# Kernel optimization log

Measured on AMD Instinct MI355X. Metric: run time of the kernel, lower is better.

## Reference

```python
import jax, jax.numpy as jnp
from jax import lax
import numpy as np

D_MODEL = 1024
BATCH = 4
SEQ = 4096
DEPTH = 2

GRID_W = 64
CTX_LEN = 256
HEAD_DIM = 64
ROPE_BASE = 10000.0
EPS = 1e-6
NEG = -1e30
A_Q_HEADS = D_MODEL // (2 * HEAD_DIM)
A_KV_HEADS = 2
WINDOW = 128
BLOCK = 128
B_DV = 128
B_DK = 64
B_HEADS = D_MODEL // (2 * B_DV)
GATE_RANK = 16
GATE_TAU = 16.0
GLA_CHUNK = 64
C_HEADS = D_MODEL // HEAD_DIM
NA_ROWS = 8
NA_COLS = 16
NA_QCOLS = 16
NA_KCOLS = 32
D_FF = -(-8 * D_MODEL // (3 * 256)) * 256

A_Q = A_Q_HEADS * HEAD_DIM
A_KV = A_KV_HEADS * HEAD_DIM
B_QK = B_HEADS * B_DK
B_V = B_HEADS * B_DV
AB_SIZES = (A_Q, A_KV, A_KV, B_QK, B_QK, B_V, B_V, GATE_RANK, GATE_RANK)
AB_SPLITS = [int(s) for s in np.cumsum(AB_SIZES)[:-1]]
AB_IN = int(sum(AB_SIZES))
AB_OUT = A_Q + B_V
N_EVEN = (DEPTH + 1) // 2
N_ODD = DEPTH // 2


def rms_norm(x, g):
    xf = x.astype(jnp.float32)
    y = xf * lax.rsqrt(jnp.mean(xf * xf, axis=-1, keepdims=True) + EPS)
    return (y * g.astype(jnp.float32)).astype(x.dtype)


def to_heads(t, n):
    b, s, _ = t.shape
    return t.reshape(b, s, n, -1).transpose(0, 2, 1, 3)


def from_heads(t):
    b, n, s, d = t.shape
    return t.transpose(0, 2, 1, 3).reshape(b, s, n * d)


def axial_angles(T):
    nf = HEAD_DIM // 4
    inv = ROPE_BASE ** (-jnp.arange(nf, dtype=jnp.float32) / nf)
    t = jnp.arange(T)
    row = (t // GRID_W).astype(jnp.float32)
    col = (t % GRID_W).astype(jnp.float32)
    return row[:, None] * inv[None, :], col[:, None] * inv[None, :]


def rope_2d(t, ang_r, ang_c):
    half = t.shape[-1] // 2
    def rot(u, ang):
        u1, u2 = jnp.split(u, 2, axis=-1)
        cos = jnp.cos(ang).astype(u.dtype)
        sin = jnp.sin(ang).astype(u.dtype)
        return jnp.concatenate([u1 * cos - u2 * sin, u2 * cos + u1 * sin], axis=-1)
    return jnp.concatenate([rot(t[..., :half], ang_r), rot(t[..., half:], ang_c)], axis=-1)


def window_attention(q, k, v, qc, kc, vc, sink, need_ctx):
    b, hq, T, dh = q.shape
    hkv = k.shape[1]
    g = hq // hkv
    nb = T // BLOCK
    scale = dh ** -0.5
    qb = q.reshape(b, hkv, g, nb, BLOCK, dh)

    def band(t):
        tp = jnp.pad(t, ((0, 0), (0, 0), (BLOCK, BLOCK), (0, 0))).reshape(b, hkv, nb + 2, BLOCK, dh)
        return jnp.concatenate([tp[:, :, :-2], tp[:, :, 1:-1], tp[:, :, 2:]], axis=3)

    kb, vb = band(k), band(v)
    s_loc = jnp.einsum('bhgnqd,bhnkd->bhgnqk', qb, kb).astype(jnp.float32) * scale
    qpos = jnp.arange(nb)[:, None] * BLOCK + jnp.arange(BLOCK)[None, :]
    kpos = (jnp.arange(nb)[:, None] - 1) * BLOCK + jnp.arange(3 * BLOCK)[None, :]
    valid = ((jnp.abs(qpos[:, :, None] - kpos[:, None, :]) <= WINDOW)
             & (kpos >= 0)[:, None, :] & (kpos < T)[:, None, :])
    s_loc = jnp.where(valid, s_loc, NEG)
    s_ctx = jnp.einsum('bhgnqd,bhld->bhgnql', qb, kc).astype(jnp.float32) * scale
    sink_f = sink.astype(jnp.float32).reshape(1, hkv, g, 1, 1, 1)
    sink_l = jnp.broadcast_to(sink_f, s_loc.shape[:-1] + (1,))
    p = jax.nn.softmax(jnp.concatenate([s_loc, s_ctx, sink_l], axis=-1), axis=-1)
    nk = 3 * BLOCK
    L = kc.shape[2]
    o = (jnp.einsum('bhgnqk,bhnkd->bhgnqd', p[..., :nk].astype(v.dtype), vb)
         + jnp.einsum('bhgnql,bhld->bhgnqd', p[..., nk:nk + L].astype(v.dtype), vc))
    o = o.reshape(b, hq, T, dh)
    oc = None
    if need_ctx:
        qcb = qc.reshape(b, hkv, g, L, dh)
        sc = jnp.einsum('bhgqd,bhkd->bhgqk', qcb, kc).astype(jnp.float32) * scale
        sink_c = jnp.broadcast_to(sink.astype(jnp.float32).reshape(1, hkv, g, 1, 1), sc.shape[:-1] + (1,))
        pc = jax.nn.softmax(jnp.concatenate([sc, sink_c], axis=-1), axis=-1)
        oc = jnp.einsum('bhgqk,bhkd->bhgqd', pc[..., :L].astype(vc.dtype), vc).reshape(b, hq, L, dh)
    return o, oc


def gla_chunked(q, k, v, log_a, s0):
    b, h, T, dk = q.shape
    dv = v.shape[-1]
    n = T // GLA_CHUNK
    r = lambda t: t.reshape(b, h, n, GLA_CHUNK, t.shape[-1])
    q, k, v, la = r(q), r(k), r(v), r(log_a)
    cum = jnp.cumsum(la, axis=3)
    cum_last = cum[:, :, :, -1:, :]
    qg = q * jnp.exp(cum)
    kg = k * jnp.exp(-cum)
    kd = k * jnp.exp(cum_last - cum)
    causal = jnp.tril(jnp.ones((GLA_CHUNK, GLA_CHUNK), dtype=bool))
    att = jnp.where(causal, jnp.einsum('bhncd,bhnsd->bhncs', qg, kg), 0.0)
    o = jnp.einsum('bhncs,bhnsv->bhncv', att, v)
    ds = jnp.einsum('bhncd,bhncv->bhndv', kd, v)
    decay = jnp.exp(cum_last[:, :, :, 0, :])

    def step(s, inp):
        dcy, d = inp
        return dcy[..., None] * s + d, s

    s_fin, s_in = lax.scan(step, s0, (jnp.moveaxis(decay, 2, 0), jnp.moveaxis(ds, 2, 0)))
    s_in = jnp.moveaxis(s_in, 0, 2)
    o = o + jnp.einsum('bhncd,bhndv->bhncv', qg, s_in)
    return o.reshape(b, h, T, dv), s_fin


def gla_final_state(k, v, log_a):
    cum = jnp.cumsum(log_a, axis=2)
    kd = k * jnp.exp(cum[:, :, -1:, :] - cum)
    return jnp.einsum('bhtd,bhtv->bhdv', kd, v)


def bidir_gla(q, k, v, lf, lb, qc, kc, vc, lfc, lbc, need_ctx):
    flip = lambda t: t[:, :, ::-1]
    b, h, _, dk = q.shape
    dv = v.shape[-1]
    oc = None
    if need_ctx:
        zero = jnp.zeros((b, h, dk, dv), jnp.float32)
        oc_f, sc_f = gla_chunked(qc, kc, vc, lfc, zero)
        oc_b, sc_b = gla_chunked(flip(qc), flip(kc), flip(vc), flip(lbc), zero)
        oc = oc_f + flip(oc_b)
    else:
        sc_f = gla_final_state(kc, vc, lfc)
        sc_b = gla_final_state(flip(kc), flip(vc), flip(lbc))
    o_f, _ = gla_chunked(q, k, v, lf, sc_f)
    o_b, _ = gla_chunked(flip(q), flip(k), flip(v), flip(lb), sc_b)
    return o_f + flip(o_b), oc


def parallel_window_gla(hl, hc, w_in, w_out, sink, gf_w, gf_b, gb_w, gb_b, norm_g, ang_r, ang_c, need_ctx):
    def project(h):
        aq, ak, av, bq, bk, bv, bo, rf, rb = jnp.split(h @ w_in, AB_SPLITS, axis=-1)
        log_f = jax.nn.log_sigmoid((rf @ gf_w + gf_b).astype(jnp.float32)) / GATE_TAU
        log_b = jax.nn.log_sigmoid((rb @ gb_w + gb_b).astype(jnp.float32)) / GATE_TAU
        a = (to_heads(aq, A_Q_HEADS), to_heads(ak, A_KV_HEADS), to_heads(av, A_KV_HEADS))
        g = (to_heads(bq, B_HEADS).astype(jnp.float32) * B_DK ** -0.5,
             to_heads(bk, B_HEADS).astype(jnp.float32),
             to_heads(bv, B_HEADS).astype(jnp.float32),
             to_heads(log_f, B_HEADS), to_heads(log_b, B_HEADS))
        return a, g, bo

    (aq, ak, av), (bq, bk, bv, lf, lb), bo = project(hl)
    (aqc, akc, avc), (bqc, bkc, bvc, lfc, lbc), boc = project(hc)
    aq = rope_2d(aq, ang_r, ang_c)
    ak = rope_2d(ak, ang_r, ang_c)
    oa, oac = window_attention(aq, ak, av, aqc, akc, avc, sink, need_ctx)
    ob, obc = bidir_gla(bq, bk, bv, lf, lb, bqc, bkc, bvc, lfc, lbc, need_ctx)

    def gla_out(o, og):
        o = o * lax.rsqrt(jnp.mean(o * o, axis=-1, keepdims=True) + EPS)
        o = o * norm_g.astype(jnp.float32).reshape(B_HEADS, 1, B_DV)
        return from_heads(o).astype(og.dtype) * jax.nn.silu(og)

    yl = jnp.concatenate([from_heads(oa), gla_out(ob, bo)], axis=-1) @ w_out
    yc = None
    if need_ctx:
        yc = jnp.concatenate([from_heads(oac), gla_out(obc, boc)], axis=-1) @ w_out
    return yl, yc


def neighbourhood_attention(q, k, v, kc, vc, rel_bias):
    b, h, T, dh = q.shape
    rows = T // GRID_W
    kh = min(NA_ROWS, rows)
    scale = dh ** -0.5
    n_seg = GRID_W // NA_QCOLS
    kg = k.reshape(b, h, rows, GRID_W, dh)
    vg = v.reshape(b, h, rows, GRID_W, dh)
    qcol = np.arange(GRID_W).reshape(n_seg, NA_QCOLS)
    cs = np.clip(qcol - NA_COLS // 2, 0, GRID_W - NA_COLS)
    seg_start = np.clip(np.arange(n_seg) * NA_QCOLS - NA_COLS // 2, 0, GRID_W - NA_KCOLS)
    keycol = seg_start[:, None] + np.arange(NA_KCOLS)[None, :]
    col_ok = (keycol[:, None, :] >= cs[:, :, None]) & (keycol[:, None, :] < cs[:, :, None] + NA_COLS)
    col_off = np.clip(keycol[:, None, :] - qcol[:, :, None] + NA_COLS - 1, 0, 2 * NA_COLS - 2)
    bias_cols = rel_bias.astype(jnp.float32)[:, :, col_off]
    col_ok = jnp.asarray(col_ok)[:, :, None, :]

    def row_block(args):
        r, q_row = args
        rs = jnp.clip(r - kh // 2, 0, rows - kh)
        k_seg = lax.dynamic_slice_in_dim(kg, rs, kh, axis=2)[:, :, :, keycol]
        v_seg = lax.dynamic_slice_in_dim(vg, rs, kh, axis=2)[:, :, :, keycol]
        q_seg = q_row.reshape(b, h, n_seg, NA_QCOLS, dh)
        s = jnp.einsum('bhjqd,bhrjkd->bhjqrk', q_seg, k_seg).astype(jnp.float32) * scale
        row_off = rs + jnp.arange(kh) - r + NA_ROWS - 1
        bias = bias_cols[:, row_off].transpose(0, 2, 3, 1, 4)
        s = jnp.where(col_ok, s + bias[None], NEG)
        s_loc = s.reshape(b, h, n_seg, NA_QCOLS, kh * NA_KCOLS)
        s_ctx = jnp.einsum('bhjqd,bhld->bhjql', q_seg, kc).astype(jnp.float32) * scale
        p = jax.nn.softmax(jnp.concatenate([s_loc, s_ctx], axis=-1), axis=-1)
        nloc = kh * NA_KCOLS
        p_loc = p[..., :nloc].reshape(b, h, n_seg, NA_QCOLS, kh, NA_KCOLS).astype(v.dtype)
        o = (jnp.einsum('bhjqrk,bhrjkd->bhjqd', p_loc, v_seg)
             + jnp.einsum('bhjql,bhld->bhjqd', p[..., nloc:].astype(vc.dtype), vc))
        return o.reshape(b, h, GRID_W, dh)

    q_rows = jnp.moveaxis(q.reshape(b, h, rows, GRID_W, dh), 2, 0)
    out = lax.map(row_block, (jnp.arange(rows), q_rows))
    return jnp.moveaxis(out, 0, 2).reshape(b, h, T, dh)


def neighbourhood_mixer(hl, hc, w_in, w_out, rel_bias, need_ctx):
    q, k, v = [to_heads(t, C_HEADS) for t in jnp.split(hl @ w_in, 3, axis=-1)]
    qc, kc, vc = [to_heads(t, C_HEADS) for t in jnp.split(hc @ w_in, 3, axis=-1)]
    yl = from_heads(neighbourhood_attention(q, k, v, kc, vc, rel_bias)) @ w_out
    yc = None
    if need_ctx:
        sc = jnp.einsum('bhqd,bhkd->bhqk', qc, kc).astype(jnp.float32) * HEAD_DIM ** -0.5
        pc = jax.nn.softmax(sc, axis=-1).astype(vc.dtype)
        yc = from_heads(jnp.einsum('bhqk,bhkd->bhqd', pc, vc)) @ w_out
    return yl, yc
# ... rest of the reference not shown
```

## Files before the change

kernel.hip:

```cpp
#include <hip/hip_runtime.h>
#include <hip/hip_cooperative_groups.h>
#include <cstdio>
#include <cstdint>
namespace cg = cooperative_groups;
namespace pg8 {
#define PG8_LAS __attribute__((address_space(3)))
typedef unsigned short bf16_t;
typedef short bf16x8 __attribute__((ext_vector_type(8)));
typedef float f32x4 __attribute__((ext_vector_type(4)));
typedef unsigned u32x4 __attribute__((ext_vector_type(4)));
constexpr int BM = 256, BK = 64, HALF = 128, HTB = HALF * BK * 2  , STAGE_BYTES = 8 * HTB, NXCD = 8, WGM = 8;

__host__ __device__ __forceinline__ int lds_byte(int r, int c) { const int st = (r >> 4) * 2 + (c >> 5), rr = r & 15, cc = c & 31, ob = rr * 64 + cc * 2; return st * 1024 + (ob ^ (((ob >> 9) & 1) << 5)); }
__host__ __device__ __forceinline__ void stage_rc(int b, int& R, int& C) { const int st = b / 1024, sb = b % 1024, swz = sb ^ (((sb >> 9) & 1) << 5); R = (st >> 1) * 16 + swz / 64; C = (st & 1) * 32 + (swz % 64) / 2; }
__host__ __device__ __forceinline__ int perm32(int rho) { const int n = rho >> 4, i = rho & 15; return 8 * (i >> 2) + 4 * n + (i & 3); }

struct Unit { int pm, pn; };
struct Gemm { const bf16_t* A; const bf16_t* Bt; int M, N, K; };

struct StaticOrder {
    int nM, nN, nwg, G, c;
    __host__ __device__ void init(int M, int N, int G_, int c_) { nM = M / BM; nN = N / BM; nwg = nM * nN; G = G_; c = c_; }
    __host__ __device__ bool next(int i, Unit& u) const {
        const long L = (long)i * G + c; if (L >= nwg) return false;
// ... 318 lines not shown
#pragma unroll
                for (int w = 0; w < 8; ++w) t += red[(w * 5 + s) * 64 + l];
                const int c2 = (u % 96) * 64 + l;
                ((float*)(ws + WS_MOD))[(size_t)(layer * 5 + s) * 6144 + c2] = t + a.in[I_BMOD][layer * 6144 + c2]; }
            __syncthreads();
        }
        __syncthreads();
    }
    LAS float* scr = (LAS float*)(lds + wave * 16384);
    const int gw = blockIdx.x * NWAVES + wave, NGW = gridDim.x * NWAVES;
    constexpr int I_1 = 16 * 73, I_2 = 16 * 32, I_3 = 16 * 176, I_4 = 44 * 32, I_5 = 16 * 96, I_6 = 16 * 32;
    constexpr int NITEMS = I_1 + I_2 + 2 * I_3 + 2 * I_4 + I_5 + I_6;
    for (int it = gw; it < NITEMS; it += NGW) {
        int r = it;
        if (r < I_1) { xpose_plain(a.in[I_ABWI], 1024, 2336, (bf16*)(ws + WS_WABI), r, scr, lane); continue; } r -= I_1;
        if (r < I_2) { xpose_plain(a.in[I_ABWO], 1024, 1024, (bf16*)(ws + WS_WABO), r, scr, lane); continue; } r -= I_2;
        if (r < I_3) { xpose_ffnin(a.in[I_WFI], (bf16*)(ws + WS_WFI), r, scr, lane); continue; } r -= I_3;
        if (r < I_3) { xpose_ffnin(a.in[I_WFI] + (size_t)1024 * 5632, (bf16*)(ws + WS_WFI) + (size_t)5632 * 1024, r, scr, lane); continue; } r -= I_3;
        if (r < I_4) { xpose_plain(a.in[I_WFO], FF, 1024, (bf16*)(ws + WS_WFO), r, scr, lane); continue; } r -= I_4;
        if (r < I_4) { xpose_plain(a.in[I_WFO] + (size_t)FF * 1024, FF, 1024, (bf16*)(ws + WS_WFO) + (size_t)1024 * FF, r, scr, lane); continue; } r -= I_4;
        if (r < I_5) { xpose_plain(a.in[I_NAWI], 1024, 3072, (bf16*)(ws + WS_WNI), r, scr, lane); continue; } r -= I_5;
        xpose_plain(a.in[I_NAWO], 1024, 1024, (bf16*)(ws + WS_WNO), r, scr, lane);
    }
    { u32x4* z = (u32x4*)((bf16*)(ws + WS_WABI) + (size_t)2336 * 1024); const u32x4 zero = {0u, 0u, 0u, 0u};
      for (int i = blockIdx.x * NTHR + tid; i < 224 * 128; i += gridDim.x * NTHR) z[i] = zero; }
}

DI void row_op(const float* xsrc, const bf16* y, const float* gpost, const float* gate, float* xdst,
               const float* gpre, const float* shift, const float* scale, bf16* hdst, int lane) {
    f32x4 v[4];
#pragma unroll
    for (int j = 0; j < 4; ++j) v[j] = *((const f32x4*)xsrc + lane + 64 * j);
    if (y) {
        f32x4 yv[4]; float s = 0.f;
#pragma unroll
        for (int j = 0; j < 4; ++j) { const u32x2 w = *((const u32x2*)y + lane + 64 * j);
            yv[j] = (f32x4){__uint_as_float(w.x << 16), __uint_as_float(w.x & 0xffff0000u), __uint_as_float(w.y << 16), __uint_as_float(w.y & 0xffff0000u)};
            s += (yv[j].x * yv[j].x + yv[j].y * yv[j].y) + (yv[j].z * yv[j].z + yv[j].w * yv[j].w); }
        const float rstd = __builtin_amdgcn_rsqf(wave_sum(s) * (1.0f / D) + EPS);
#pragma unroll
        for (int j = 0; j < 4; ++j) { const f32x4 gp = *((const f32x4*)gpost + lane + 64 * j), gt = *((const f32x4*)gate + lane + 64 * j);
            v[j] = v[j] + gt * (yv[j] * rstd * gp); }
    }
    if (xdst) {
#pragma unroll
        for (int j = 0; j < 4; ++j) *((f32x4*)xdst + lane + 64 * j) = v[j];
    }
    if (hdst) {
        float s = 0.f;
#pragma unroll
        for (int j = 0; j < 4; ++j) s += (v[j].x * v[j].x + v[j].y * v[j].y) + (v[j].z * v[j].z + v[j].w * v[j].w);
        const float rstd = __builtin_amdgcn_rsqf(wave_sum(s) * (1.0f / D) + EPS);
#pragma unroll
        for (int j = 0; j < 4; ++j) { const f32x4 gp = *((const f32x4*)gpre + lane + 64 * j), sh = *((const f32x4*)shift + lane + 64 * j), sc = *((const f32x4*)scale + lane + 64 * j);
            const f32x4 h = v[j] * rstd * gp * (sc + 1.0f) + sh;
            u32x2 w; w.x = pk2(h.x, h.y); w.y = pk2(h.z, h.w);
            *((u32x2*)hdst + lane + 64 * j) = w; }
    }
}
DI void phase_rows(const Args& a, int mode, int layer, int lane, int wave) {
    unsigned char* ws = a.ws;
    const float* MOD = (const float*)(ws + WS_MOD);
    bf16* H = (bf16*)(ws + WS_HO); const bf16* YF = (const bf16*)(ws + WS_YF); float* XC = (float*)(ws + WS_XC);
    const int gw = blockIdx.x * NWAVES + wave, NGW = gridDim.x * NWAVES;
    const int nrows = (layer == 0) ? MT : NLAT;
    for (int m = gw; m < nrows; m += NGW) {
        const bool lat = m < NLAT; const int s = lat ? (m >> 12) : 4;
        const float* mod = MOD + (size_t)(layer * 5 + s) * 6144;
        float* xcur = lat ? a.out + (size_t)m * D : XC + (size_t)(m - NLAT) * D;
        if (mode == 0) {
            const float* xin = lat ? a.in[I_X] + (size_t)m * D : a.in[I_CTX] + (size_t)(m - NLAT) * D;
            row_op(xin, nullptr, nullptr, nullptr, nullptr, a.in[I_GMPRE], mod, mod + 1024, H + (size_t)m * D, lane);
        } else if (mode == 1) {
            const float* xin = (layer == 0) ? (lat ? a.in[I_X] + (size_t)m * D : a.in[I_CTX] + (size_t)(m - NLAT) * D) : xcur;
            row_op(xin, YF + (size_t)m * D, a.in[I_GMPOST] + layer * D, mod + 2048, xcur, a.in[I_GFPRE] + layer * D, mod + 3072, mod + 4096, H + (size_t)m * D, lane);
        } else {
            if (layer == 0) { const float* mod1 = MOD + (size_t)(5 + s) * 6144;
                row_op(xcur, YF + (size_t)m * D, a.in[I_GFPOST], mod + 5120, xcur, a.in[I_GMPRE] + D, mod1, mod1 + 1024, H + (size_t)m * D, lane); }
            else row_op(xcur, YF + (size_t)m * D, a.in[I_GFPOST] + D, mod + 5120, xcur, nullptr, nullptr, nullptr, nullptr, lane);
        }
    }
}

struct KVFrag { bf16x8 kf[2][2]; bf16x8 vf[4]; };
DI void kv_load(KVFrag& f, const bf16* kp, int kld, const bf16* vp, int vld, int fr, int fq) {
#pragma unroll
    for (int h = 0; h < 2; ++h)
#pragma unroll
        for (int ks = 0; ks < 2; ++ks) f.kf[h][ks] = *(const bf16x8*)(kp + (size_t)((fr >> 2) * 8 + h * 4 + (fr & 3)) * kld + ks * 32 + fq * 8);
#pragma unroll
    for (int nt = 0; nt < 4; ++nt) f.vf[nt] = *(const bf16x8*)(vp + (size_t)(nt * 16 + fr) * vld + fq * 8);
}
template <int MODE>
DI void attn_one(f32x4 (&o)[4], float& mrun, float& lrun, const bf16x8 (&qf)[2], const KVFrag& f, float sc2, int d0, unsigned okmask, const float (&bias)[8]) {
    f32x4 s0 = {0.f, 0.f, 0.f, 0.f}, s1 = {0.f, 0.f, 0.f, 0.f};
    s0 = MFMA16(f.kf[0][0], qf[0], s0); s0 = MFMA16(f.kf[0][1], qf[1], s0);
    s1 = MFMA16(f.kf[1][0], qf[0], s1); s1 = MFMA16(f.kf[1][1], qf[1], s1);
    float sv[8] = {s0[0], s0[1], s0[2], s0[3], s1[0], s1[1], s1[2], s1[3]};
    float mx = -1e30f;
#pragma unroll
    for (int i = 0; i < 8; ++i) {
        float t = sv[i] * sc2;
        if (MODE == 1) { const int dd = d0 - i; t = (dd >= -128 && dd <= 128) ? t : -1e30f; }
        if (MODE == 2) { t = ((okmask >> i) & 1u) ? t + bias[i] : -1e30f; }
        sv[i] = t; mx = fmaxf(mx, t);
    }
    mx = fmaxf(mx, __shfl_xor(mx, 16)); mx = fmaxf(mx, __shfl_xor(mx, 32));
    const float mn = fmaxf(mrun, mx), alpha = fast_exp2(mrun - mn);
    float p[8], ps = 0.f;
#pragma unroll
    for (int i = 0; i < 8; ++i) { p[i] = fast_exp2(sv[i] - mn); ps += p[i]; }
    ps += __shfl_xor(ps, 16); ps += __shfl_xor(ps, 32);
    lrun = lrun * alpha + ps; mrun = mn;
    const bf16x8 pf = pack8(p);
#pragma unroll
    for (int nt = 0; nt < 4; ++nt) { o[nt] = o[nt] * alpha; o[nt] = MFMA16(f.vf[nt], pf, o[nt]); }
}
DI void attn_store1(const f32x4 (&o)[4], float lrun, bf16* op, int fq) {
    const float inv = 1.0f / lrun;
#pragma unroll
    for (int nt = 0; nt < 4; ++nt) { u32x2 w; w.x = pk2(o[nt][0] * inv, o[nt][1] * inv); w.y = pk2(o[nt][2] * inv, o[nt][3] * inv);
        *(u32x2*)(op + nt * 16 + fq * 4) = w; }
}

DI void window_attn_tile(const Args& a, int wt, int lane) {
    const bf16* P = (const bf16*)(a.ws + WS_P); const bf16* VtA = (const bf16*)(a.ws + WS_YF); bf16* O = (bf16*)(a.ws + WS_HO);
    const int fr = lane & 15, fq = lane >> 4;
    const bool isctx = wt >= 2048;
    int b, kvh, q0; size_t qrow;
    if (!isctx) { b = wt >> 9; kvh = (wt >> 8) & 1; q0 = (wt & 255) * 16; qrow = (size_t)b * SEQ + q0 + fr; }
    else { const int ct = wt - 2048; b = ct >> 5; kvh = (ct >> 4) & 1; q0 = (ct & 15) * 16; qrow = (size_t)NLAT + b * CTXL + q0 + fr; }
    bf16x8 qf[4][2]; f32x4 o[4][4]; float mrun[4], lrun[4];
#pragma unroll
    for (int g = 0; g < 4; ++g) {
#pragma unroll
        for (int ks = 0; ks < 2; ++ks) qf[g][ks] = *(const bf16x8*)(P + qrow * LDP0 + C_AQ + (kvh * 4 + g) * 64 + ks * 32 + fq * 8);
#pragma unroll
        for (int nt = 0; nt < 4; ++nt) o[g][nt] = (f32x4){0.f, 0.f, 0.f, 0.f};
        mrun[g] = a.in[I_SINK][kvh * 4 + g] * LOG2E; lrun[g] = 1.0f;
    }
    const float sc2 = 0.125f * LOG2E;
    const float nob[8] = {0.f, 0.f, 0.f, 0.f, 0.f, 0.f, 0.f, 0.f};
    const bf16* vbase = VtA + (size_t)((b * 2 + kvh) * 64) * KEYS;
    const bf16* kctx = P + (size_t)(NLAT + b * CTXL) * LDP0 + C_AK + kvh * 64;
    const bf16* kloc = P + (size_t)(b * SEQ) * LDP0 + C_AK + kvh * 64;
    const int tlo = (q0 - 128 > 0 ? q0 - 128 : 0) & ~31, thi = (q0 + 16 + 128 < SEQ) ? q0 + 16 + 128 : SEQ;
    const int ntile = isctx ? 8 : 8 + (thi - tlo + 31) / 32;
#define WIN_LOAD(F, t) do { const int t_ = (t); if (t_ < 8) kv_load(F, kctx + (size_t)(t_ * 32) * LDP0, LDP0, vbase + SEQ + t_ * 32, KEYS, fr, fq); \
        else { const int k0_ = tlo + (t_ - 8) * 32; kv_load(F, kloc + (size_t)k0_ * LDP0, LDP0, vbase + k0_, KEYS, fr, fq); } } while (0)
#define WIN_PROC(F, t) do { const int t_ = (t); const int d0_ = t_ < 8 ? 0 : q0 + fr - (tlo + (t_ - 8) * 32) - fq * 8; \
        _Pragma("unroll") for (int g = 0; g < 4; ++g) attn_one<1>(o[g], mrun[g], lrun[g], qf[g], F, sc2, d0_, 0u, nob); } while (0)
    KVFrag A, B;
    WIN_LOAD(A, 0);
    for (int t = 0; t < ntile; t += 2) {
        if (t + 1 < ntile) WIN_LOAD(B, t + 1);
        WIN_PROC(A, t);
        if (t + 1 < ntile) { if (t + 2 < ntile) WIN_LOAD(A, t + 2); WIN_PROC(B, t + 1); }
    }
#undef WIN_LOAD
#undef WIN_PROC
#pragma unroll
    for (int g = 0; g < 4; ++g) attn_store1(o[g], lrun[g], O + qrow * D + (kvh * 4 + g) * 64, fq);
}

template <int NR>
DI void na_attn_group(const Args& a, int gid, int lane, LAS float* btab  ) {
    const bf16* P = (const bf16*)(a.ws + WS_P); const bf16* VtC = (const bf16*)(a.ws + WS_YF); bf16* O = (bf16*)(a.ws + WS_HO);
    const int fr = lane & 15, fq = lane >> 4;
    constexpr int NRG = 64 / NR; const int j = gid & 3, r0 = ((gid >> 2) % NRG) * NR, h = ((gid >> 2) / NRG) & 15, b = (gid >> 2) / (NRG * 16);
    { const float* relb = a.in[I_RELB] + h * 465;
      for (int i = lane; i < 465; i += 64) btab[i] = relb[i] * LOG2E;
      asm volatile("s_waitcnt vmcnt(0) lgkmcnt(0)" ::: "memory"); }
    bf16x8 qf[NR][2]; f32x4 o[NR][4]; float mrun[NR], lrun[NR];
#pragma unroll
    for (int qi = 0; qi < NR; ++qi) { const size_t qrow = (size_t)b * SEQ + (r0 + qi) * 64 + j * 16 + fr;
#pragma unroll
        for (int ks = 0; ks < 2; ++ks) qf[qi][ks] = *(const bf16x8*)(P + qrow * LDP1 + h * 64 + ks * 32 + fq * 8);
#pragma unroll
        for (int nt = 0; nt < 4; ++nt) o[qi][nt] = (f32x4){0.f, 0.f, 0.f, 0.f};
        mrun[qi] = -1e30f; lrun[qi] = 0.f; }
    const float sc2 = 0.125f * LOG2E;
    const float nob[8] = {0.f, 0.f, 0.f, 0.f, 0.f, 0.f, 0.f, 0.f};
    const bf16* vbase = VtC + (size_t)((b * 16 + h) * 64) * KEYS;
    const bf16* kctx = P + (size_t)(NLAT + b * CTXL) * LDP1 + 1024 + h * 64;
    const bf16* kloc = P + (size_t)(b * SEQ) * LDP1 + 1024 + h * 64;
    const int seg_start = j == 0 ? 0 : (j == 1 ? 8 : (j == 2 ? 24 : 32));
    const int qcol = j * 16 + fr; const int cs = qcol - 8 < 0 ? 0 : (qcol - 8 > 48 ? 48 : qcol - 8);
    unsigned okmask = 0u; int coloff[8];
#pragma unroll
    for (int i = 0; i < 8; ++i) { const int keycol = seg_start + fq * 8 + i; if (keycol >= cs && keycol < cs + 16) okmask |= 1u << i;
        int co = keycol - qcol + 15; co = co < 0 ? 0 : (co > 30 ? 30 : co); coloff[i] = co; }
    const int rsa = r0 - 4 < 0 ? 0 : (r0 - 4 > 56 ? 56 : r0 - 4);
    const int rsb = r0 + NR - 1 - 4 < 0 ? 0 : (r0 + NR - 1 - 4 > 56 ? 56 : r0 + NR - 1 - 4);
    const int nloc = rsb + 8 - rsa, ntile = 8 + nloc;
#define NA_LOAD(F, t) do { const int t_ = (t); if (t_ < 8) kv_load(F, kctx + (size_t)(t_ * 32) * LDP1, LDP1, vbase + SEQ + t_ * 32, KEYS, fr, fq); \
        else { const int k0_ = (rsa + t_ - 8) * 64 + seg_start; kv_load(F, kloc + (size_t)k0_ * LDP1, LDP1, vbase + k0_, KEYS, fr, fq); } } while (0)
#define NA_PROC(F, t) do { const int t_ = (t); \
        if (t_ < 8) { _Pragma("unroll") for (int qi = 0; qi < NR; ++qi) attn_one<0>(o[qi], mrun[qi], lrun[qi], qf[qi], F, sc2, 0, 0u, nob); } \
        else { const int R_ = rsa + t_ - 8; \
            _Pragma("unroll") for (int qi = 0; qi < NR; ++qi) { const int r_ = r0 + qi; const int rs_ = r_ - 4 < 0 ? 0 : (r_ - 4 > 56 ? 56 : r_ - 4); \
                if (R_ >= rs_ && R_ < rs_ + 8) { const LAS float* rb_ = btab + (R_ - r_ + 7) * 31; float bias_[8]; \
                    _Pragma("unroll") for (int e = 0; e < 8; ++e) bias_[e] = rb_[coloff[e]]; \
                    attn_one<2>(o[qi], mrun[qi], lrun[qi], qf[qi], F, sc2, 0, okmask, bias_); } } } } while (0)
    KVFrag A, B;
    NA_LOAD(A, 0);
    for (int t = 0; t < ntile; t += 2) {
        if (t + 1 < ntile) NA_LOAD(B, t + 1);
        NA_PROC(A, t);
        if (t + 1 < ntile) { if (t + 2 < ntile) NA_LOAD(A, t + 2); NA_PROC(B, t + 1); }
    }
#undef NA_LOAD
#undef NA_PROC
#pragma unroll
    for (int qi = 0; qi < NR; ++qi) attn_store1(o[qi], lrun[qi], O + ((size_t)b * SEQ + (r0 + qi) * 64 + j * 16 + fr) * D + h * 64, fq);
}

DI void vt_unit(const bf16* P, int ldp, int vcol, int nh, bf16* Vt, int unit, LAS unsigned char* scr, int lane) {
    const int kb = unit % 68, bh = unit / 68, h = bh % nh, b = bh / nh;
    const size_t row0 = kb < 64 ? (size_t)b * SEQ + kb * 64 : (size_t)NLAT + b * CTXL + (kb - 64) * 64;
    LAS unsigned short* t = (LAS unsigned short*)scr;
#pragma unroll
    for (int i = 0; i < 8; ++i) { const int key = (lane >> 3) + 8 * i, ch = lane & 7;
        const u32x4 v = *(const u32x4*)(P + (row0 + key) * ldp + vcol + h * 64 + ch * 8);
        *(LAS u32x4*)(t + key * 72 + ch * 8) = v; }
    asm volatile("s_waitcnt lgkmcnt(0)" ::: "memory");
    bf16* dst = Vt + (size_t)(bh * 64 + lane) * KEYS + kb * 64;
#pragma unroll
    for (int g8 = 0; g8 < 8; ++g8) { unsigned short e[8];
#pragma unroll
        for (int i = 0; i < 8; ++i) e[i] = t[(g8 * 8 + i) * 72 + lane];
        u32x4 w; w.x = e[0] | ((unsigned)e[1] << 16); w.y = e[2] | ((unsigned)e[3] << 16); w.z = e[4] | ((unsigned)e[5] << 16); w.w = e[6] | ((unsigned)e[7] << 16);
        *(u32x4*)(dst + g8 * 8) = w; }
    asm volatile("s_waitcnt lgkmcnt(0)" ::: "memory");
}

constexpr int L_GW = 0, L_CUM = 4608, L_A = 21248, L_B = 30464, L_ATT = 39680, L_VT = 48896, L_SSQ = 67328, L_TOT = 67840;
DI size_t chunk_row0(int b, int n) { return n < 64 ? (size_t)b * SEQ + n * 64 : (size_t)NLAT + b * CTXL + (n - 64) * 64; }
DI float* st_ptr(const Args& a, int seq, int n) { return n < 64 ? a.out + (size_t)(seq * 64 + n) * 8192 : (float*)(a.ws + WS_STC) + (size_t)(seq * 4 + (n - 64)) * 8192; }

DI void gla_cum(const Args& a, LAS unsigned char* lds, const bf16* P, size_t row0, int h, int dir, int tid) {
    LAS float* rfl = (LAS float*)(lds + L_GW); LAS float* tot = (LAS float*)(lds + L_TOT); LAS float* cum = (LAS float*)(lds + L_CUM);
    const float* gw = a.in[dir ? I_GBW : I_GFW]; const float* gb = a.in[dir ? I_GBB : I_GFB];
    const int lane = tid & 63, w = tid >> 6;
    { const int c = tid >> 3, r2 = (tid & 7) * 2; const unsigned v = *(const unsigned*)(P + (row0 + c) * LDP0 + (dir ? C_RB : C_RF) + r2);
      rfl[c * 16 + r2] = __uint_as_float(v << 16); rfl[c * 16 + r2 + 1] = __uint_as_float(v & 0xffff0000u); }
    float gwr[16];
#pragma unroll
    for (int r = 0; r < 16; ++r) gwr[r] = gw[r * 256 + h * 64 + lane];
    const float gbv = gb[h * 64 + lane];
    __syncthreads();
    float la[8];
#pragma unroll
    for (int i = 0; i < 8; ++i) { const int c = w * 8 + i; float x = gbv;
#pragma unroll
        for (int r = 0; r < 16; ++r) x += rfl[c * 16 + r] * gwr[r];
        la[i] = (fminf(x, 0.f) - log1pf(__expf(-fabsf(x)))) * (1.0f / 16.0f); }
    if (dir == 0) {
#pragma unroll
        for (int i = 1; i < 8; ++i) la[i] += la[i - 1];
        tot[w * 64 + lane] = la[7];
    } else {
#pragma unroll
        for (int i = 6; i >= 0; --i) la[i] += la[i + 1];
        tot[w * 64 + lane] = la[0];
    }
    __syncthreads();
    float off = 0.f;
#pragma unroll
    for (int w2 = 0; w2 < 8; ++w2) { const float t = tot[w2 * 64 + lane]; off += ((dir == 0) ? (w2 < w) : (w2 > w)) ? t : 0.f; }
#pragma unroll
    for (int i = 0; i < 8; ++i) cum[(w * 8 + i) * 65 + lane] = la[i] + off;
    __syncthreads();
}
DI void gla_load_vt(LAS unsigned char* lds, const bf16* P, size_t row0, int h, int tid) {
    LAS unsigned short* vT = (LAS unsigned short*)(lds + L_VT);
    const int c = tid >> 3, dg = tid & 7;
    const bf16* vp = P + (row0 + c) * LDP0 + C_BV + h * 128 + dg * 16;
    const bf16x8 v0 = *(const bf16x8*)vp, v1 = *(const bf16x8*)(vp + 8);
#pragma unroll
    for (int e = 0; e < 8; ++e) { vT[(dg * 16 + e) * 72 + c] = (unsigned short)v0[e]; vT[(dg * 16 + 8 + e) * 72 + c] = (unsigned short)v1[e]; }
}
DI void gla_g1_unit(const Args& a, LAS unsigned char* lds, int unit, int tid, int lane, int wave) {
    const bf16* P = (const bf16*)(a.ws + WS_P);
    const int n = unit % NCHUNK, seq = unit / NCHUNK, dir = seq & 1, h = (seq >> 1) & 3, b = seq >> 3;
    const size_t row0 = chunk_row0(b, n);
    gla_cum(a, lds, P, row0, h, dir, tid);
    LAS float* cum = (LAS float*)(lds + L_CUM); LAS unsigned short* kdT = (LAS unsigned short*)(lds + L_A); LAS unsigned short* vT = (LAS unsigned short*)(lds + L_VT);
    const int cend = dir ? 0 : 63;
    { const int c = tid >> 3, dg = tid & 7; float kk[8]; unpack8(*(const bf16x8*)(P + (row0 + c) * LDP0 + C_BK + h * 64 + dg * 8), kk);
#pragma unroll
      for (int dd = 0; dd < 8; ++dd) { const int d = dg * 8 + dd; const float v = kk[dd] * __expf(cum[cend * 65 + d] - cum[c * 65 + d]); kdT[d * 72 + c] = (unsigned short)(pk2(v, 0.f) & 0xffffu); } }
    gla_load_vt(lds, P, row0, h, tid);
    if (tid < 64) ((float*)(a.ws + WS_DEC))[(size_t)(seq * NCHUNK + n) * 64 + tid] = __expf(cum[cend * 65 + tid]);
    __syncthreads();
    const int fr = lane & 15, fq = lane >> 4;
    bf16x8 av[2];
#pragma unroll
    for (int ks = 0; ks < 2; ++ks) av[ks] = *(const LAS bf16x8*)(vT + (wave * 16 + fr) * 72 + ks * 32 + fq * 8);
    float* st = st_ptr(a, seq, n);
#pragma unroll
    for (int nt = 0; nt < 4; ++nt) { f32x4 acc = {0.f, 0.f, 0.f, 0.f};
#pragma unroll
        for (int ks = 0; ks < 2; ++ks) { const bf16x8 bk = *(const LAS bf16x8*)(kdT + (nt * 16 + fr) * 72 + ks * 32 + fq * 8); acc = MFMA16(av[ks], bk, acc); }
#pragma unroll
        for (int r = 0; r < 4; ++r) st[(wave * 16 + fq * 4 + r) * 64 + nt * 16 + fr] = acc[r]; }
    __syncthreads();
}
DI void gla_scan(const Args& a, int tid) {
    const float* DEC = (const float*)(a.ws + WS_DEC);
    for (int e = blockIdx.x * NTHR + tid; e < 32 * 8192; e += gridDim.x * NTHR) {
        const int seq = e >> 13, el = e & 8191, dk = el & 63, dir = seq & 1;
        float S = 0.f;
        for (int s4 = 0; s4 < NCHUNK; s4 += 4) {
            float* p[4]; float t[4], dc[4];
#pragma unroll
            for (int i = 0; i < 4; ++i) { const int step = s4 + i; const int n = dir == 0 ? (step < 4 ? 64 + step : step - 4) : (step < 4 ? 67 - step : 67 - step);
                p[i] = st_ptr(a, seq, n) + el; t[i] = *p[i]; dc[i] = DEC[(size_t)(seq * NCHUNK + n) * 64 + dk]; }
#pragma unroll
            for (int i = 0; i < 4; ++i) { *p[i] = S; S = dc[i] * S + t[i]; }
        }
    }
}
DI void gla_g3_unit(const Args& a, LAS unsigned char* lds, int unit, int tid, int lane, int wave) {
    const bf16* P = (const bf16*)(a.ws + WS_P); bf16* O = (bf16*)(a.ws + WS_HO);
    const int n = unit % NCHUNK, bh = unit / NCHUNK, h = bh & 3, b = bh >> 2;
    const size_t row0 = chunk_row0(b, n);
    LAS float* cum = (LAS float*)(lds + L_CUM); LAS unsigned short* qg = (LAS unsigned short*)(lds + L_A); LAS unsigned short* kg = (LAS unsigned short*)(lds + L_B);
    LAS unsigned short* att = (LAS unsigned short*)(lds + L_ATT); LAS unsigned short* vT = (LAS unsigned short*)(lds + L_VT); LAS float* ssq = (LAS float*)(lds + L_SSQ);
    const int fr = lane & 15, fq = lane >> 4, ct = wave & 3, dvh = wave >> 2;
    gla_load_vt(lds, P, row0, h, tid);
    f32x4 acc[4];
#pragma unroll
    for (int nt = 0; nt < 4; ++nt) acc[nt] = (f32x4){0.f, 0.f, 0.f, 0.f};
    for (int dir = 0; dir < 2; ++dir) {
        gla_cum(a, lds, P, row0, h, dir, tid);
        { const int c = tid >> 3, dg = tid & 7; float qq[8], kk[8], oq[8], ok[8];
          unpack8(*(const bf16x8*)(P + (row0 + c) * LDP0 + C_BQ + h * 64 + dg * 8), qq); unpack8(*(const bf16x8*)(P + (row0 + c) * LDP0 + C_BK + h * 64 + dg * 8), kk);
#pragma unroll
          for (int dd = 0; dd < 8; ++dd) { const float cu = cum[c * 65 + dg * 8 + dd]; oq[dd] = qq[dd] * 0.125f * __expf(cu); ok[dd] = kk[dd] * __expf(-cu); }
          *(LAS bf16x8*)(qg + c * 72 + dg * 8) = pack8(oq); *(LAS bf16x8*)(kg + c * 72 + dg * 8) = pack8(ok); }
        __syncthreads();
        bf16x8 bq[2];
#pragma unroll
        for (int ks = 0; ks < 2; ++ks) bq[ks] = *(const LAS bf16x8*)(qg + (ct * 16 + fr) * 72 + ks * 32 + fq * 8);
#pragma unroll
        for (int si = 0; si < 2; ++si) { const int st = dvh * 2 + si; f32x4 s = {0.f, 0.f, 0.f, 0.f};
#pragma unroll
            for (int ks = 0; ks < 2; ++ks) { const bf16x8 ak = *(const LAS bf16x8*)(kg + (st * 16 + fr) * 72 + ks * 32 + fq * 8); s = MFMA16(ak, bq[ks], s); }
            const int cpos = ct * 16 + fr; float pv[4];
#pragma unroll
            for (int r = 0; r < 4; ++r) { const int spos = st * 16 + fq * 4 + r; const bool keep = dir == 0 ? (spos <= cpos) : (spos >= cpos); pv[r] = keep ? s[r] : 0.f; }
            u32x2 w; w.x = pk2(pv[0], pv[1]); w.y = pk2(pv[2], pv[3]);
            *(LAS u32x2*)(att + cpos * 72 + st * 16 + fq * 4) = w; }
        __syncthreads();
        bf16x8 ba[2];
#pragma unroll
        for (int ks = 0; ks < 2; ++ks) ba[ks] = *(const LAS bf16x8*)(att + (ct * 16 + fr) * 72 + ks * 32 + fq * 8);
        const float* st = st_ptr(a, (bh * 2 + dir), n);
#pragma unroll
        for (int nt = 0; nt < 4; ++nt) { const int dvt = dvh * 4 + nt;
#pragma unroll
            for (int ks = 0; ks < 2; ++ks) {
                const bf16x8 av = *(const LAS bf16x8*)(vT + (dvt * 16 + fr) * 72 + ks * 32 + fq * 8);
                acc[nt] = MFMA16(av, ba[ks], acc[nt]);
                const f32x4 s0 = *(const f32x4*)(st + (dvt * 16 + fr) * 64 + ks * 32 + fq * 8), s1 = *(const f32x4*)(st + (dvt * 16 + fr) * 64 + ks * 32 + fq * 8 + 4);
                const float sf[8] = {s0[0], s0[1], s0[2], s0[3], s1[0], s1[1], s1[2], s1[3]};
                acc[nt] = MFMA16(pack8(sf), bq[ks], acc[nt]); } }
        __syncthreads();
    }
    float sq = 0.f;
#pragma unroll
    for (int nt = 0; nt < 4; ++nt) sq += (acc[nt][0] * acc[nt][0] + acc[nt][1] * acc[nt][1]) + (acc[nt][2] * acc[nt][2] + acc[nt][3] * acc[nt][3]);
    sq += __shfl_xor(sq, 16); sq += __shfl_xor(sq, 32);
    if (fq == 0) ssq[wave * 16 + fr] = sq;
    __syncthreads();
    const float tot = ssq[wave * 16 + fr] + ssq[(wave ^ 4) * 16 + fr];
    const float rstd = __builtin_amdgcn_rsqf(tot * (1.0f / 128.0f) + EPS);
    const size_t row = row0 + ct * 16 + fr;
#pragma unroll
    for (int nt = 0; nt < 4; ++nt) { const int dv0 = (dvh * 4 + nt) * 16 + fq * 4;
        const f32x4 g4 = *(const f32x4*)(a.in[I_GNORM] + h * 128 + dv0);
        const u32x2 bw = *(const u32x2*)(P + row * LDP0 + C_BO + h * 128 + dv0);
        const float g0 = __uint_as_float(bw.x << 16), g1 = __uint_as_float(bw.x & 0xffff0000u), g2 = __uint_as_float(bw.y << 16), g3 = __uint_as_float(bw.y & 0xffff0000u);
        u32x2 w; w.x = pk2(acc[nt][0] * rstd * g4[0] * silu_f(g0), acc[nt][1] * rstd * g4[1] * silu_f(g1));
        w.y = pk2(acc[nt][2] * rstd * g4[2] * silu_f(g2), acc[nt][3] * rstd * g4[3] * silu_f(g3));
        *(u32x2*)(O + row * D + 512 + h * 128 + dv0) = w; }
    __syncthreads();
}

DI void rope_row(bf16* prow, int t, int lane) {
    const int prow_pos = t >> 6, pcol_pos = t & 63;
#pragma unroll
    for (int i = 0; i < 5; ++i) { const int pi = lane + 64 * i, head = pi >> 5, rem = pi & 31, half = rem >> 4, j = rem & 15;
        const int c1 = head * 64 + half * 32 + j, pos = half ? pcol_pos : prow_pos;
        const float cs = ROPE_COS[pos * 16 + j], sn = ROPE_SIN[pos * 16 + j];
        const float u1 = bf2f(prow[c1]), u2 = bf2f(prow[c1 + 16]);
        prow[c1] = (unsigned short)(pk2(u1 * cs - u2 * sn, 0.f) & 0xffffu); prow[c1 + 16] = (unsigned short)(pk2(u2 * cs + u1 * sn, 0.f) & 0xffffu); }
}

constexpr int NPHASE = 19;
#ifndef NA_NR
#define NA_NR 2
#endif
#ifndef PROBE_MASK
#define PROBE_MASK 0u
#endif
#define REPS(k) (((PROBE_MASK >> (k)) & 1u) ? 2 : 1)
__global__ void __launch_bounds__(NTHR, 2) fwd_kernel(Args a) {
    extern __shared__ __attribute__((aligned(16))) unsigned char lds_raw[];
    LAS unsigned char* lds = (LAS unsigned char*)lds_raw;
    const int tid = threadIdx.x, lane = tid & 63, wave = __builtin_amdgcn_readfirstlane(tid >> 6);
    const int G = gridDim.x, gw = blockIdx.x * NWAVES + wave, NGW = G * NWAVES;
    unsigned char* ws = a.ws;
    const int lo = a.ph_lo, hi = a.ph_hi;
#define IN(k) (lo <= (k) && (k) < hi)
#ifndef PROBE_SYNC
#define PROBE_SYNC 1
#endif
    volatile LAS unsigned* MISC = (volatile LAS unsigned*)(lds + 131072 + 320);
    if (tid < 32) MISC[tid] = 0u;
    __syncthreads();
    unsigned* barw = (unsigned*)(ws + WS_CTL);
    XcdBarrier xbar; xbar.bar = barw; xbar.x = 0; xbar.st = MISC + 8;
#define SEAM(k) do { if (IN(k) && IN((k) + 1)) { for (int sr_ = 0; sr_ < PROBE_SYNC; ++sr_) { if ((k) == 0) { cg::this_grid().sync(); if (sr_ == 0) xbar = xcd_barrier_post(barw, MISC + 8); } else xcd_barrier(xbar); } } } while (0)
    bf16* H = (bf16*)(ws + WS_HO); bf16* YF = (bf16*)(ws + WS_YF); bf16* P = (bf16*)(ws + WS_P);

    if (IN(0)) { if (blockIdx.x == 0) { for (int i = tid; i < XCD_BAR_WORDS; i += NTHR) barw[i] = 0u; }
        for (int rep = 0; rep < REPS(0); ++rep) { phase_prologue(a, lds, tid, lane, wave); __syncthreads(); } } SEAM(0);
    if (IN(1)) { for (int rep = 0; rep < REPS(1); ++rep) phase_rows(a, 0, 0, lane, wave); } SEAM(1);
    if (IN(2)) { pg8::Gemm g{H, (const bf16*)(ws + WS_WABI), MT, LDP0, D}; pg8::StaticOrder S; S.init(MT, LDP0, G, (int)blockIdx.x);
        EpiStore E{P, LDP0}; pg8::gemm_phase<EpiStore, pg8::StaticOrder, true, true>(lds, g, S, E); if (REPS(2) > 1) { pg8::gemm_phase<EpiStore, pg8::StaticOrder, true, true>(lds, g, S, E); } } SEAM(2);
    if (IN(3)) {
        for (int rep = 0; rep < REPS(3); ++rep) for (int u = blockIdx.x; u < 32 * NCHUNK; u += G) gla_g1_unit(a, lds, u, tid, lane, wave);
        __syncthreads();
        for (int m = gw; m < NLAT; m += NGW) rope_row(P + (size_t)m * LDP0, m & 4095, lane);
        for (int u = gw; u < NBATCH * 2 * 68; u += NGW) vt_unit(P, LDP0, C_AV, 2, YF, u, lds + wave * 16384, lane);
    } SEAM(3);
    if (IN(4)) {
        for (int rep = 0; rep < REPS(4); ++rep) for (int wt = gw; wt < 2176; wt += NGW) window_attn_tile(a, wt, lane);
        gla_scan(a, tid);
    } SEAM(4);
    if (IN(5)) { for (int rep = 0; rep < REPS(5); ++rep) for (int u = blockIdx.x; u < 16 * NCHUNK; u += G) gla_g3_unit(a, lds, u, tid, lane, wave); } SEAM(5);
    if (IN(6)) { pg8::Gemm g{H, (const bf16*)(ws + WS_WABO), MT, D, D}; pg8::StaticOrder S; S.init(MT, D, G, (int)blockIdx.x);
        EpiStore E{YF, D}; pg8::gemm_phase<EpiStore, pg8::StaticOrder, true, true>(lds, g, S, E); if (REPS(6) > 1) { pg8::gemm_phase<EpiStore, pg8::StaticOrder, true, true>(lds, g, S, E); } } SEAM(6);
    if (IN(7)) { for (int rep = 0; rep < REPS(7); ++rep) phase_rows(a, 1, 0, lane, wave); } SEAM(7);
    if (IN(8)) { pg8::Gemm g{H, (const bf16*)(ws + WS_WFI), MT, 2 * FF, D}; pg8::StaticOrder S; S.init(MT, 2 * FF, G, (int)blockIdx.x);
        EpiSwiglu E{P, FF}; pg8::gemm_phase<EpiSwiglu, pg8::StaticOrder, true, true>(lds, g, S, E); if (REPS(8) > 1) { pg8::gemm_phase<EpiSwiglu, pg8::StaticOrder, true, true>(lds, g, S, E); } } SEAM(8);
    if (IN(9)) { pg8::Gemm g{P, (const bf16*)(ws + WS_WFO), MT, D, FF}; pg8::StaticOrder S; S.init(MT, D, G, (int)blockIdx.x);
// ... 44 lines not shown
```

Baseline: 1.549 ms.

## Add lazy softmax rescale, permlane reductions, branchless KV prefetch, hoisted GLA loads

The attention inner step now reduces across quads with permlane16/32 swaps instead of shfl_xor. It only rescales the accumulator and running sum when some lane's max grows, skipping the per-tile alpha multiply otherwise. KV tile prefetch in the window and neighbourhood attention loops becomes branchless, with clamped tile indices that issue a redundant load at the tail. The GLA kernels hoist global loads of K, Q and inter-chunk state ahead of the cumsum and barriers to overlap latency, and log1pf is replaced by the fast __logf. The trade-offs are more registers held live and slightly lower precision in the log term.

```diff
diff --git a/kernel.hip b/kernel.hip
--- a/kernel.hip
+++ b/kernel.hip
@@ -424,6 +424,20 @@
     }
 }
 
+DI float xmax_quads(float x) {
+    unsigned u = __float_as_uint(x);
+    auto r = __builtin_amdgcn_permlane16_swap(u, u, false, false);
+    u = __float_as_uint(fmaxf(__uint_as_float(r[0]), __uint_as_float(r[1])));
+    auto r2 = __builtin_amdgcn_permlane32_swap(u, u, false, false);
+    return fmaxf(__uint_as_float(r2[0]), __uint_as_float(r2[1]));
+}
+DI float xsum_quads(float x) {
+    unsigned u = __float_as_uint(x);
+    auto r = __builtin_amdgcn_permlane16_swap(u, u, false, false);
+    u = __float_as_uint(__uint_as_float(r[0]) + __uint_as_float(r[1]));
+    auto r2 = __builtin_amdgcn_permlane32_swap(u, u, false, false);
+    return __uint_as_float(r2[0]) + __uint_as_float(r2[1]);
+}
 struct KVFrag { bf16x8 kf[2][2]; bf16x8 vf[4]; };
 DI void kv_load(KVFrag& f, const bf16* kp, int kld, const bf16* vp, int vld, int fr, int fq) {
 #pragma unroll
@@ -447,16 +461,20 @@
         if (MODE == 2) { t = ((okmask >> i) & 1u) ? t + bias[i] : -1e30f; }
         sv[i] = t; mx = fmaxf(mx, t);
     }
-    mx = fmaxf(mx, __shfl_xor(mx, 16)); mx = fmaxf(mx, __shfl_xor(mx, 32));
-    const float mn = fmaxf(mrun, mx), alpha = fast_exp2(mrun - mn);
+    mx = xmax_quads(mx);
+    if (__builtin_amdgcn_ballot_w64(mx > mrun) != 0ull) {
+        const float mn = fmaxf(mrun, mx), alpha = fast_exp2(mrun - mn);
+        lrun *= alpha; mrun = mn;
+#pragma unroll
+        for (int nt = 0; nt < 4; ++nt) o[nt] = o[nt] * alpha;
+    }
     float p[8], ps = 0.f;
 #pragma unroll
-    for (int i = 0; i < 8; ++i) { p[i] = fast_exp2(sv[i] - mn); ps += p[i]; }
-    ps += __shfl_xor(ps, 16); ps += __shfl_xor(ps, 32);
-    lrun = lrun * alpha + ps; mrun = mn;
+    for (int i = 0; i < 8; ++i) { p[i] = fast_exp2(sv[i] - mrun); ps += p[i]; }
+    lrun += xsum_quads(ps);
     const bf16x8 pf = pack8(p);
 #pragma unroll
-    for (int nt = 0; nt < 4; ++nt) { o[nt] = o[nt] * alpha; o[nt] = MFMA16(f.vf[nt], pf, o[nt]); }
+    for (int nt = 0; nt < 4; ++nt) o[nt] = MFMA16(f.vf[nt], pf, o[nt]);
 }
 DI void attn_store1(const f32x4 (&o)[4], float lrun, bf16* op, int fq) {
     const float inv = 1.0f / lrun;
@@ -488,16 +506,17 @@
     const bf16* kloc = P + (size_t)(b * SEQ) * LDP0 + C_AK + kvh * 64;
     const int tlo = (q0 - 128 > 0 ? q0 - 128 : 0) & ~31, thi = (q0 + 16 + 128 < SEQ) ? q0 + 16 + 128 : SEQ;
     const int ntile = isctx ? 8 : 8 + (thi - tlo + 31) / 32;
-#define WIN_LOAD(F, t) do { const int t_ = (t); if (t_ < 8) kv_load(F, kctx + (size_t)(t_ * 32) * LDP0, LDP0, vbase + SEQ + t_ * 32, KEYS, fr, fq); \
-        else { const int k0_ = tlo + (t_ - 8) * 32; kv_load(F, kloc + (size_t)k0_ * LDP0, LDP0, vbase + k0_, KEYS, fr, fq); } } while (0)
+#define WIN_LOAD(F, t) do { const int t_ = (t); const int k0_ = t_ < 8 ? t_ * 32 : tlo + (t_ - 8) * 32; \
+        kv_load(F, (t_ < 8 ? kctx : kloc) + (size_t)k0_ * LDP0, LDP0, vbase + (t_ < 8 ? SEQ : 0) + k0_, KEYS, fr, fq); } while (0)
 #define WIN_PROC(F, t) do { const int t_ = (t); const int d0_ = t_ < 8 ? 0 : q0 + fr - (tlo + (t_ - 8) * 32) - fq * 8; \
         _Pragma("unroll") for (int g = 0; g < 4; ++g) attn_one<1>(o[g], mrun[g], lrun[g], qf[g], F, sc2, d0_, 0u, nob); } while (0)
     KVFrag A, B;
     WIN_LOAD(A, 0);
     for (int t = 0; t < ntile; t += 2) {
-        if (t + 1 < ntile) WIN_LOAD(B, t + 1);
+        WIN_LOAD(B, (t + 1 < ntile ? t + 1 : ntile - 1));
         WIN_PROC(A, t);
-        if (t + 1 < ntile) { if (t + 2 < ntile) WIN_LOAD(A, t + 2); WIN_PROC(B, t + 1); }
+        WIN_LOAD(A, (t + 2 < ntile ? t + 2 : ntile - 1));
+        if (t + 1 < ntile) WIN_PROC(B, t + 1);
     }
 #undef WIN_LOAD
 #undef WIN_PROC
@@ -535,8 +554,8 @@
     const int rsa = r0 - 4 < 0 ? 0 : (r0 - 4 > 56 ? 56 : r0 - 4);
     const int rsb = r0 + NR - 1 - 4 < 0 ? 0 : (r0 + NR - 1 - 4 > 56 ? 56 : r0 + NR - 1 - 4);
     const int nloc = rsb + 8 - rsa, ntile = 8 + nloc;
-#define NA_LOAD(F, t) do { const int t_ = (t); if (t_ < 8) kv_load(F, kctx + (size_t)(t_ * 32) * LDP1, LDP1, vbase + SEQ + t_ * 32, KEYS, fr, fq); \
-        else { const int k0_ = (rsa + t_ - 8) * 64 + seg_start; kv_load(F, kloc + (size_t)k0_ * LDP1, LDP1, vbase + k0_, KEYS, fr, fq); } } while (0)
+#define NA_LOAD(F, t) do { const int t_ = (t); const int k0_ = t_ < 8 ? t_ * 32 : (rsa + t_ - 8) * 64 + seg_start; \
+        kv_load(F, (t_ < 8 ? kctx : kloc) + (size_t)k0_ * LDP1, LDP1, vbase + (t_ < 8 ? SEQ : 0) + k0_, KEYS, fr, fq); } while (0)
 #define NA_PROC(F, t) do { const int t_ = (t); \
         if (t_ < 8) { _Pragma("unroll") for (int qi = 0; qi < NR; ++qi) attn_one<0>(o[qi], mrun[qi], lrun[qi], qf[qi], F, sc2, 0, 0u, nob); } \
         else { const int R_ = rsa + t_ - 8; \
@@ -547,9 +566,10 @@
     KVFrag A, B;
     NA_LOAD(A, 0);
     for (int t = 0; t < ntile; t += 2) {
-        if (t + 1 < ntile) NA_LOAD(B, t + 1);
+        NA_LOAD(B, (t + 1 < ntile ? t + 1 : ntile - 1));
         NA_PROC(A, t);
-        if (t + 1 < ntile) { if (t + 2 < ntile) NA_LOAD(A, t + 2); NA_PROC(B, t + 1); }
+        NA_LOAD(A, (t + 2 < ntile ? t + 2 : ntile - 1));
+        if (t + 1 < ntile) NA_PROC(B, t + 1);
     }
 #undef NA_LOAD
 #undef NA_PROC
@@ -596,7 +616,7 @@
     for (int i = 0; i < 8; ++i) { const int c = w * 8 + i; float x = gbv;
 #pragma unroll
         for (int r = 0; r < 16; ++r) x += rfl[c * 16 + r] * gwr[r];
-        la[i] = (fminf(x, 0.f) - log1pf(__expf(-fabsf(x)))) * (1.0f / 16.0f); }
+        la[i] = (fminf(x, 0.f) - __logf(1.0f + __expf(-fabsf(x)))) * (1.0f / 16.0f); }
     if (dir == 0) {
 #pragma unroll
         for (int i = 1; i < 8; ++i) la[i] += la[i - 1];
@@ -626,13 +646,14 @@
     const bf16* P = (const bf16*)(a.ws + WS_P);
     const int n = unit % NCHUNK, seq = unit / NCHUNK, dir = seq & 1, h = (seq >> 1) & 3, b = seq >> 3;
     const size_t row0 = chunk_row0(b, n);
+    const bf16x8 kraw = *(const bf16x8*)(P + (row0 + (tid >> 3)) * LDP0 + C_BK + h * 64 + (tid & 7) * 8);
+    gla_load_vt(lds, P, row0, h, tid);
     gla_cum(a, lds, P, row0, h, dir, tid);
     LAS float* cum = (LAS float*)(lds + L_CUM); LAS unsigned short* kdT = (LAS unsigned short*)(lds + L_A); LAS unsigned short* vT = (LAS unsigned short*)(lds + L_VT);
     const int cend = dir ? 0 : 63;
-    { const int c = tid >> 3, dg = tid & 7; float kk[8]; unpack8(*(const bf16x8*)(P + (row0 + c) * LDP0 + C_BK + h * 64 + dg * 8), kk);
+    { const int c = tid >> 3, dg = tid & 7; float kk[8]; unpack8(kraw, kk);
 #pragma unroll
       for (int dd = 0; dd < 8; ++dd) { const int d = dg * 8 + dd; const float v = kk[dd] * __expf(cum[cend * 65 + d] - cum[c * 65 + d]); kdT[d * 72 + c] = (unsigned short)(pk2(v, 0.f) & 0xffffu); } }
-    gla_load_vt(lds, P, row0, h, tid);
     if (tid < 64) ((float*)(a.ws + WS_DEC))[(size_t)(seq * NCHUNK + n) * 64 + tid] = __expf(cum[cend * 65 + tid]);
     __syncthreads();
     const int fr = lane & 15, fq = lane >> 4;
@@ -674,10 +695,17 @@
     f32x4 acc[4];
 #pragma unroll
     for (int nt = 0; nt < 4; ++nt) acc[nt] = (f32x4){0.f, 0.f, 0.f, 0.f};
+    const bf16x8 qraw = *(const bf16x8*)(P + (row0 + (tid >> 3)) * LDP0 + C_BQ + h * 64 + (tid & 7) * 8), kraw = *(const bf16x8*)(P + (row0 + (tid >> 3)) * LDP0 + C_BK + h * 64 + (tid & 7) * 8);
     for (int dir = 0; dir < 2; ++dir) {
+        const float* st = st_ptr(a, (bh * 2 + dir), n);
+        f32x4 sraw[4][2][2];
+#pragma unroll
+        for (int nt = 0; nt < 4; ++nt)
+#pragma unroll
+            for (int ks = 0; ks < 2; ++ks) { const float* sp = st + ((dvh * 4 + nt) * 16 + fr) * 64 + ks * 32 + fq * 8; sraw[nt][ks][0] = *(const f32x4*)sp; sraw[nt][ks][1] = *(const f32x4*)(sp + 4); }
         gla_cum(a, lds, P, row0, h, dir, tid);
         { const int c = tid >> 3, dg = tid & 7; float qq[8], kk[8], oq[8], ok[8];
-          unpack8(*(const bf16x8*)(P + (row0 + c) * LDP0 + C_BQ + h * 64 + dg * 8), qq); unpack8(*(const bf16x8*)(P + (row0 + c) * LDP0 + C_BK + h * 64 + dg * 8), kk);
+          unpack8(qraw, qq); unpack8(kraw, kk);
 #pragma unroll
           for (int dd = 0; dd < 8; ++dd) { const float cu = cum[c * 65 + dg * 8 + dd]; oq[dd] = qq[dd] * 0.125f * __expf(cu); ok[dd] = kk[dd] * __expf(-cu); }
           *(LAS bf16x8*)(qg + c * 72 + dg * 8) = pack8(oq); *(LAS bf16x8*)(kg + c * 72 + dg * 8) = pack8(ok); }
@@ -698,14 +726,13 @@
         bf16x8 ba[2];
 #pragma unroll
         for (int ks = 0; ks < 2; ++ks) ba[ks] = *(const LAS bf16x8*)(att + (ct * 16 + fr) * 72 + ks * 32 + fq * 8);
-        const float* st = st_ptr(a, (bh * 2 + dir), n);
 #pragma unroll
         for (int nt = 0; nt < 4; ++nt) { const int dvt = dvh * 4 + nt;
 #pragma unroll
             for (int ks = 0; ks < 2; ++ks) {
                 const bf16x8 av = *(const LAS bf16x8*)(vT + (dvt * 16 + fr) * 72 + ks * 32 + fq * 8);
                 acc[nt] = MFMA16(av, ba[ks], acc[nt]);
-                const f32x4 s0 = *(const f32x4*)(st + (dvt * 16 + fr) * 64 + ks * 32 + fq * 8), s1 = *(const f32x4*)(st + (dvt * 16 + fr) * 64 + ks * 32 + fq * 8 + 4);
+                const f32x4 s0 = sraw[nt][ks][0], s1 = sraw[nt][ks][1];
                 const float sf[8] = {s0[0], s0[1], s0[2], s0[3], s1[0], s1[1], s1[2], s1[3]};
                 acc[nt] = MFMA16(pack8(sf), bq[ks], acc[nt]); } }
         __syncthreads();
```

Result: faster. 1.505 ms (-2.9%).
